# Performance work log

Hardware: AMD Instinct MI355X
Metric: run time of the kernel (lower is better)

The kernel has to match this reference:

```python
"""Hybrid bidirectional encoder trunk (2 layers), applied with shared weights to two request batches.

Each layer (post-norm, DeepNorm):  x <- LayerNorm(ALPHA * x + W_out( g_a * A(x) + g_r * R(x) ))
  one combined input projection of x gives: q/k/v for 3 dilated head groups, attention SiLU gate,
  recurrent-branch input, recurrent SiLU gate, and the two per-channel merge-gate logits.
  A: LongNet-style dilated sliding-window attention, head groups (window, dilation) = (128,1),(512,4),(2048,16),
     keys gathered by stride (residue classes), +-window/2 tokens each side, T5 relative bias (shared table),
     groups combined per head slot with weights proportional to their softmax denominators; SiLU gated; projected to D_MODEL.
  R: centred width-4 depthwise conv, then forward and backward RG-LRU scans (separate gates / Lambda), summed; SiLU gated;
     projected to D_MODEL.
Inputs : x_prompt (BATCH, SEQ, D_MODEL), x_sample (DEC_BATCH, DEC_SEQ, D_MODEL), weights.
Outputs: (y_prompt (BATCH, SEQ, D_MODEL), y_sample (DEC_BATCH, DEC_SEQ, D_MODEL)).
"""
import jax, jax.numpy as jnp
from jax import lax
import numpy as np

D_MODEL = 2048
BATCH = 1
SEQ = 8192
DEPTH = 2
DEC_BATCH = 2
DEC_SEQ = 16384

HEAD_DIM = 128
HEADS_PER_GROUP = 4
DILATED_GROUPS = ((128, 1), (512, 4), (2048, 16))
N_GROUPS = len(DILATED_GROUPS)
N_ATTN_HEADS = N_GROUPS * HEADS_PER_GROUP
D_ATTN = N_ATTN_HEADS * HEAD_DIM
D_ATTN_OUT = HEADS_PER_GROUP * HEAD_DIM
Q_BLOCK = 64
NEG_INF = -1e30
D_RNN = D_MODEL
N_RNN_BLOCKS = 16
RNN_BLOCK = D_RNN // N_RNN_BLOCKS
CONV_WIDTH = 4
CONV_LEFT = 2
LRU_C = 8.0
REL_BUCKETS = 32
REL_MAX_DIST = 1024
ALPHA = (2.0 * DEPTH) ** 0.25
BETA = (8.0 * DEPTH) ** -0.25
LN_EPS = 1e-5
SPLITS = (D_ATTN, 2 * D_ATTN, 3 * D_ATTN, 3 * D_ATTN + D_ATTN_OUT,
          3 * D_ATTN + D_ATTN_OUT + D_RNN, 3 * D_ATTN + D_ATTN_OUT + 2 * D_RNN)
N_IN = 3 * D_ATTN + D_ATTN_OUT + 2 * D_RNN + 2 * D_MODEL


def t5_bucket(rel):
    """T5 bidirectional relative-position bucket for integer offsets rel = key - query (numpy, static)."""
    nb = REL_BUCKETS // 2
    max_exact = nb // 2
    ret = (rel > 0).astype(np.int32) * nb
    n = np.abs(rel)
    large = max_exact + (np.log(np.maximum(n, max_exact) / max_exact)
                         / np.log(REL_MAX_DIST / max_exact) * (nb - max_exact)).astype(np.int32)
    large = np.minimum(large, nb - 1)
    return (ret + np.where(n < max_exact, n, large)).astype(np.int32)


def layer_norm(x, g, b):
    xf = x.astype(jnp.float32)
    mu = jnp.mean(xf, -1, keepdims=True)
    var = jnp.mean(jnp.square(xf - mu), -1, keepdims=True)
    return ((xf - mu) * lax.rsqrt(var + LN_EPS) * g + b).astype(x.dtype)


def banded_attention(q, k, v, bias_tab, half):
    """Sliding-window attention, |i-j| <= half, on sequences q,k,v: (N, L, H, E).
    bias_tab: (2*half+1, H) bias per offset. Returns o (N, L, H, E) f32 and lse (N, L, H) f32."""
    N, L, H, E = q.shape
    nb = -(-L // Q_BLOCK)
    Lp = nb * Q_BLOCK
    W = Q_BLOCK + 2 * half
    qb = jnp.pad(q, ((0, 0), (0, Lp - L), (0, 0), (0, 0))).reshape(N, nb, Q_BLOCK, H, E)
    pad_kv = ((0, 0), (half, Lp - L + half), (0, 0), (0, 0))
    idx = np.arange(nb)[:, None] * Q_BLOCK + np.arange(W)[None, :]
    kb = jnp.pad(k, pad_kv)[:, idx]
    vb = jnp.pad(v, pad_kv)[:, idx].astype(jnp.float32)
    off = np.arange(W)[None, :] - half - np.arange(Q_BLOCK)[:, None]
    kpos = idx - half
    valid = (np.abs(off) <= half)[None] & ((kpos >= 0) & (kpos < L))[:, None, :]
    bias = jnp.transpose(bias_tab[np.clip(off, -half, half) + half], (2, 0, 1)).astype(jnp.float32)
    s = jnp.einsum('nbqhe,nbkhe->nbhqk', qb, kb, preferred_element_type=jnp.float32) * (E ** -0.5)
    s = jnp.where(valid[None, :, None], s + bias[None, None], NEG_INF)
    m = jnp.max(s, -1, keepdims=True)
    p = jnp.exp(s - m)
    den = jnp.sum(p, -1, keepdims=True)
    o = jnp.einsum('nbhqk,nbkhe->nbqhe', p, vb) / jnp.transpose(den, (0, 1, 3, 2, 4))
    lse = jnp.transpose((m + jnp.log(den))[..., 0], (0, 1, 3, 2))
    return o.reshape(N, Lp, H, E)[:, :L], lse.reshape(N, Lp, H)[:, :L]


def dilated_attention(q, k, v, rel_bias):
    """q,k,v: (B, S, N_ATTN_HEADS, E). Returns (B, S, HEADS_PER_GROUP, E)."""
    B, S, _, E = q.shape
    outs, lses = [], []
    for g, (window, dil) in enumerate(DILATED_GROUPS):
        half = window // (2 * dil)
        L = S // dil
        hs = slice(g * HEADS_PER_GROUP, (g + 1) * HEADS_PER_GROUP)
        tab = rel_bias[t5_bucket(np.arange(-half, half + 1) * dil)][:, hs]

        def split(t):
            return t[:, :, hs].reshape(B, L, dil, HEADS_PER_GROUP, E).transpose(0, 2, 1, 3, 4) \
                .reshape(B * dil, L, HEADS_PER_GROUP, E)

        o, lse = banded_attention(split(q), split(k), split(v), tab, half)
        outs.append(o.reshape(B, dil, L, HEADS_PER_GROUP, E).transpose(0, 2, 1, 3, 4)
                    .reshape(B, S, HEADS_PER_GROUP, E))
        lses.append(lse.reshape(B, dil, L, HEADS_PER_GROUP).transpose(0, 2, 1, 3)
                    .reshape(B, S, HEADS_PER_GROUP))
    wts = jax.nn.softmax(jnp.stack(lses), axis=0)
    return jnp.sum(wts[..., None] * jnp.stack(outs), axis=0)


def _lin_combine(c1, c2):
    a1, b1 = c1
    a2, b2 = c2
    return a1 * a2, a2 * b1 + b2


def rglru(xc, w_gate, b_gate, lam, reverse):
    """RG-LRU over positions. xc: (B, S, D_RNN) f32; w_gate (2, NB, RB, RB); b_gate (2, NB, RB); lam (D_RNN,)."""
    B, S, _ = xc.shape
    xb = xc.reshape(B, S, N_RNN_BLOCKS, RNN_BLOCK)
    gates = jax.nn.sigmoid(jnp.einsum('bsnc,gncd->gbsnd', xb, w_gate.astype(jnp.float32))
                           + b_gate.astype(jnp.float32)[:, None, None])
    r = gates[0].reshape(B, S, D_RNN)
    i = gates[1].reshape(B, S, D_RNN)
    log_a = -LRU_C * r * jax.nn.softplus(-lam.astype(jnp.float32))
    a = jnp.exp(log_a)
    b = jnp.sqrt(-jnp.expm1(2.0 * log_a)) * (i * xc)
    _, h = lax.associative_scan(_lin_combine, (a, b), axis=1, reverse=reverse)
    return h


def encoder_layer(x, w_in, b_in, conv_w, conv_b, lru_w, lru_b, lru_lam,
                  w_attn_o, w_rnn_o, w_out, ln_g, ln_b, rel_bias):
    B, S, _ = x.shape
    z = x @ w_in + b_in
    q, k, v, ga, xr, gr, gm = jnp.split(z, SPLITS, axis=-1)
    hshape = (B, S, N_ATTN_HEADS, HEAD_DIM)
    oa = dilated_attention(q.reshape(hshape), k.reshape(hshape), v.reshape(hshape), rel_bias)
    ya = (oa.reshape(B, S, D_ATTN_OUT).astype(x.dtype) * jax.nn.silu(ga)) @ w_attn_o
    xp = jnp.pad(xr, ((0, 0), (CONV_LEFT, CONV_WIDTH - 1 - CONV_LEFT), (0, 0)))
    xc = conv_b + sum(xp[:, j:j + S] * conv_w[j] for j in range(CONV_WIDTH))
    xc = xc.astype(jnp.float32)
    h = rglru(xc, lru_w[0], lru_b[0], lru_lam[0], False) + rglru(xc, lru_w[1], lru_b[1], lru_lam[1], True)
    yr = (h.astype(x.dtype) * jax.nn.silu(gr)) @ w_rnn_o
    g = jax.nn.sigmoid(gm).reshape(B, S, 2, D_MODEL)
    out = (g[:, :, 0] * ya + g[:, :, 1] * yr) @ w_out
    return layer_norm(ALPHA * x + out, ln_g, ln_b)


def setup_inputs(seed: int = 0) -> dict:
    key = jax.random.key(seed)
    ks = jax.random.split(key, 16)
    f32 = jnp.float32
    x_prompt = jax.random.normal(ks[0], (BATCH, SEQ, D_MODEL), f32)
    x_sample = jax.random.normal(ks[1], (DEC_BATCH, DEC_SEQ, D_MODEL), f32)
    w_in = jax.random.normal(ks[2], (DEPTH, D_MODEL, N_IN), f32) * D_MODEL ** -0.5
    w_in = w_in.at[:, :, 2 * D_ATTN:3 * D_ATTN].multiply(BETA)
    b_in = 0.01 * jax.random.normal(ks[3], (DEPTH, N_IN), f32)
    conv_w = jax.random.normal(ks[4], (DEPTH, CONV_WIDTH, D_RNN), f32) * CONV_WIDTH ** -0.5
    conv_b = 0.01 * jax.random.normal(ks[5], (DEPTH, D_RNN), f32)
    lru_w = jax.random.normal(ks[6], (DEPTH, 2, 2, N_RNN_BLOCKS, RNN_BLOCK, RNN_BLOCK), f32) * RNN_BLOCK ** -0.5
    lru_b = 0.01 * jax.random.normal(ks[7], (DEPTH, 2, 2, N_RNN_BLOCKS, RNN_BLOCK), f32)
    a_c = jax.random.uniform(ks[8], (DEPTH, 2, D_RNN), f32, minval=0.9, maxval=0.999)
    s = a_c ** (1.0 / LRU_C)
    lru_lam = jnp.log(s) - jnp.log1p(-s)
    w_attn_o = jax.random.normal(ks[9], (DEPTH, D_ATTN_OUT, D_MODEL), f32) * (D_ATTN_OUT ** -0.5) * BETA
    w_rnn_o = jax.random.normal(ks[10], (DEPTH, D_RNN, D_MODEL), f32) * (D_RNN ** -0.5) * BETA
    w_out = jax.random.normal(ks[11], (DEPTH, D_MODEL, D_MODEL), f32) * (D_MODEL ** -0.5) * BETA
    ln_g = 1.0 + 0.02 * jax.random.normal(ks[12], (DEPTH, D_MODEL), f32)
    ln_b = 0.02 * jax.random.normal(ks[13], (DEPTH, D_MODEL), f32)
    rel_bias = 0.1 * jax.random.normal(ks[14], (REL_BUCKETS, N_ATTN_HEADS), f32)
    return {"x_prompt": x_prompt, "x_sample": x_sample, "w_in": w_in, "b_in": b_in,
            "conv_w": conv_w, "conv_b": conv_b, "lru_w": lru_w, "lru_b": lru_b, "lru_lam": lru_lam,
            "w_attn_o": w_attn_o, "w_rnn_o": w_rnn_o, "w_out": w_out,
            "ln_g": ln_g, "ln_b": ln_b, "rel_bias": rel_bias}


def trunk(x, w_in, b_in, conv_w, conv_b, lru_w, lru_b, lru_lam, w_attn_o, w_rnn_o, w_out, ln_g, ln_b, rel_bias):
    for l in range(DEPTH):
        x = encoder_layer(x, w_in[l], b_in[l], conv_w[l], conv_b[l], lru_w[l], lru_b[l], lru_lam[l],
                          w_attn_o[l], w_rnn_o[l], w_out[l], ln_g[l], ln_b[l], rel_bias)
    return x


def reference(x_prompt, x_sample, w_in, b_in, conv_w, conv_b, lru_w, lru_b, lru_lam,
              w_attn_o, w_rnn_o, w_out, ln_g, ln_b, rel_bias):
    y_prompt = trunk(x_prompt, w_in, b_in, conv_w, conv_b, lru_w, lru_b, lru_lam,
                     w_attn_o, w_rnn_o, w_out, ln_g, ln_b, rel_bias)
    y_sample = trunk(x_sample, w_in, b_in, conv_w, conv_b, lru_w, lru_b, lru_lam,
                     w_attn_o, w_rnn_o, w_out, ln_g, ln_b, rel_bias)
    return (y_prompt, y_sample)
```

## Files before the change

### kernel.hip

```cpp
#include <hip/hip_runtime.h>
#include <hip/hip_cooperative_groups.h>
#include <cstdio>
#include <cstdint>
namespace cg = cooperative_groups;

#define LAS __attribute__((address_space(3)))
typedef unsigned short bf16_t;
typedef short bf16x8 __attribute__((ext_vector_type(8)));
typedef short s16x4 __attribute__((ext_vector_type(4)));
typedef float f32x4 __attribute__((ext_vector_type(4)));
typedef float f32x2 __attribute__((ext_vector_type(2)));
typedef unsigned u32x4 __attribute__((ext_vector_type(4)));
typedef unsigned u32x2 __attribute__((ext_vector_type(2)));

constexpr int DM = 2048, NIN = 13312, NTOK = 40960;
constexpr int C_Q = 0, C_K = 1536, C_V = 3072, C_GA = 4608, C_XR = 5120, C_GR = 7168, C_GM = 9216;
constexpr int C_TA = 1536;
constexpr int C_M = C_XR;
constexpr float ALPHA = 1.4142135623730951f, LN_EPS = 1e-5f;
constexpr float LOG2E = 1.4426950408889634f, LN2 = 0.6931471805599453f;

constexpr size_t MiB = 1u << 20;
constexpr size_t WS_BIAS = 1 * MiB, WS_WIN = 2 * MiB, WS_WA = 106 * MiB, WS_WR = 110 * MiB, WS_WO = 126 * MiB, WS_LW = 142 * MiB,
                 WS_XB = 146 * MiB, WS_Z = 306 * MiB, WS_LSE = 930 * MiB, WS_AGG = 932 * MiB, WS_CARRY = 944 * MiB, WS_END = 950 * MiB;
constexpr int LDS_BYTES = 147456;

__device__ const unsigned char T5B[3][129] = {
{11,11,11,11,11,11,11,11,11,11,11,11,11,11,11,10,10,10,10,10,10,10,10,10,10,10,10,10,10,10,10,10,10,10,10,10,10,10,9,9,9,9,9,9,9,9,9,9,9,9,8,8,8,8,8,8,8,7,6,5,4,3,2,1,0,17,18,19,20,21,22,23,24,24,24,24,24,24,24,25,25,25,25,25,25,25,25,25,25,25,25,26,26,26,26,26,26,26,26,26,26,26,26,26,26,26,26,26,26,26,26,26,26,26,27,27,27,27,27,27,27,27,27,27,27,27,27,27,27},
{13,13,13,13,13,13,13,13,13,13,13,13,13,13,13,13,13,13,13,13,13,13,13,12,12,12,12,12,12,12,12,12,12,12,12,12,12,12,12,12,12,12,11,11,11,11,11,11,11,11,11,11,10,10,10,10,10,10,9,9,9,8,8,4,0,20,24,24,25,25,25,26,26,26,26,26,26,27,27,27,27,27,27,27,27,27,27,28,28,28,28,28,28,28,28,28,28,28,28,28,28,28,28,28,28,28,29,29,29,29,29,29,29,29,29,29,29,29,29,29,29,29,29,29,29,29,29,29,29},
{15,15,15,15,15,15,15,15,15,15,15,15,15,15,15,15,15,15,15,15,15,15,15,15,15,15,15,15,15,15,14,14,14,14,14,14,14,14,14,14,14,14,14,14,14,13,13,13,13,13,13,13,13,13,12,12,12,12,12,11,11,10,10,9,0,25,26,26,27,27,28,28,28,28,28,29,29,29,29,29,29,29,29,29,30,30,30,30,30,30,30,30,30,30,30,30,30,30,30,31,31,31,31,31,31,31,31,31,31,31,31,31,31,31,31,31,31,31,31,31,31,31,31,31,31,31,31,31,31}};

__device__ __forceinline__ unsigned cvt_pk_bf16(float lo, float hi) { unsigned r; asm volatile("v_cvt_pk_bf16_f32 %0, %1, %2" : "=v"(r) : "v"(lo), "v"(hi)); return r; }
__device__ __forceinline__ float bf_lo(unsigned u) { return __uint_as_float(u << 16); }
__device__ __forceinline__ float bf_hi(unsigned u) { return __uint_as_float(u & 0xffff0000u); }
__device__ __forceinline__ float bf1(bf16_t u) { return __uint_as_float(((unsigned)u) << 16); }
__device__ __forceinline__ float sigm(float x) { return __builtin_amdgcn_rcpf(1.0f + __expf(-x)); }
__device__ __forceinline__ float silu(float x) { return x * sigm(x); }

namespace pg8 {
constexpr int BM = 256, BK = 64, HALF = 128, HTB = HALF * BK * 2, STAGE_BYTES = 8 * HTB, NXCD = 8, WGM = 8;
__host__ __device__ __forceinline__ int lds_byte(int r, int c) { const int st = (r >> 4) * 2 + (c >> 5), rr = r & 15, cc = c & 31, ob = rr * 64 + cc * 2; return st * 1024 + (ob ^ (((ob >> 9) & 1) << 5)); }
__host__ __device__ __forceinline__ void stage_rc(int b, int& R, int& C) { const int st = b / 1024, sb = b % 1024, swz = sb ^ (((sb >> 9) & 1) << 5); R = (st >> 1) * 16 + swz / 64; C = (st & 1) * 32 + (swz % 64) / 2; }
__host__ __device__ __forceinline__ int perm32(int rho) { const int n = rho >> 4, i = rho & 15; return 8 * (i >> 2) + 4 * n + (i & 3); }

struct Unit { int pm, pn; };
struct Gemm { const bf16_t* A; const bf16_t* Bt; int M, N, K, lda; };

struct StaticOrder {
    int nM, nN, nwg, G, c;
    __host__ __device__ void init(int M, int N, int G_, int c_) { nM = M / BM; nN = N / BM; nwg = nM * nN; G = G_; c = c_; }
    __host__ __device__ bool next(int i, Unit& u) const {
        const long L = (long)i * G + c; if (L >= nwg) return false;
        int wgid = (int)L; { const int q = nwg / NXCD, r = nwg % NXCD, xcd = wgid % NXCD, off = wgid / NXCD; wgid = (xcd < r ? xcd * (q + 1) : r * (q + 1) + (xcd - r) * q) + off; }
        const int nig = WGM * nN, gid = wgid / nig, fm = gid * WGM, gsz = (nM - fm) < WGM ? (nM - fm) : WGM;
        u.pm = fm + ((wgid % nig) % gsz); u.pn = (wgid % nig) / gsz; return true;
    }
};

struct EpiIn {
    bf16_t* O; int ldc; const float* bias;
    __device__ __forceinline__ void operator()(const f32x4 (&acc)[2][2][4][2], const Unit& u, int wr, int wc, int fr, int fq) const {
        const int row0 = u.pm * BM + wr * 64 + fr; const int col0 = u.pn * BM + wc * 32 + 8 * fq;
        f32x4 bv[2][2];
#pragma unroll
        for (int bj = 0; bj < 2; ++bj)
#pragma unroll
            for (int n = 0; n < 2; ++n) bv[bj][n] = *(const f32x4*)(bias + col0 + bj * HALF + 4 * n);
#pragma unroll
        for (int ai = 0; ai < 2; ++ai)
#pragma unroll
            for (int m = 0; m < 4; ++m) { bf16_t* rowp = O + (size_t)(row0 + ai * HALF + m * 16) * ldc + col0;
#pragma unroll
                for (int bj = 0; bj < 2; ++bj) { const f32x4 v0 = acc[ai][bj][m][0] + bv[bj][0], v1 = acc[ai][bj][m][1] + bv[bj][1];
                    u32x4 w; w.x = cvt_pk_bf16(v0[0], v0[1]); w.y = cvt_pk_bf16(v0[2], v0[3]); w.z = cvt_pk_bf16(v1[0], v1[1]); w.w = cvt_pk_bf16(v1[2], v1[3]);
                    *(u32x4*)(rowp + bj * HALF) = w; } }
    }
};
struct EpiGateA {
    bf16_t* Z;
    __device__ __forceinline__ void operator()(const f32x4 (&acc)[2][2][4][2], const Unit& u, int wr, int wc, int fr, int fq) const {
        const int row0 = u.pm * BM + wr * 64 + fr; const int col0 = u.pn * BM + wc * 32 + 8 * fq;
#pragma unroll
        for (int ai = 0; ai < 2; ++ai)
#pragma unroll
            for (int m = 0; m < 4; ++m) { bf16_t* zr = Z + (size_t)(row0 + ai * HALF + m * 16) * NIN + col0;
#pragma unroll
                for (int bj = 0; bj < 2; ++bj) { const f32x4 v0 = acc[ai][bj][m][0], v1 = acc[ai][bj][m][1];
                    const u32x4 g = *(const u32x4*)(zr + C_GM + bj * HALF);
                    u32x4 w; w.x = cvt_pk_bf16(v0[0] * sigm(bf_lo(g.x)), v0[1] * sigm(bf_hi(g.x))); w.y = cvt_pk_bf16(v0[2] * sigm(bf_lo(g.y)), v0[3] * sigm(bf_hi(g.y)));
                    w.z = cvt_pk_bf16(v1[0] * sigm(bf_lo(g.z)), v1[1] * sigm(bf_hi(g.z))); w.w = cvt_pk_bf16(v1[2] * sigm(bf_lo(g.w)), v1[3] * sigm(bf_hi(g.w)));
                    *(u32x4*)(zr + C_TA + bj * HALF) = w; } }
    }
};
struct EpiGateR {
    bf16_t* Z;
    __device__ __forceinline__ void operator()(const f32x4 (&acc)[2][2][4][2], const Unit& u, int wr, int wc, int fr, int fq) const {
        const int row0 = u.pm * BM + wr * 64 + fr; const int col0 = u.pn * BM + wc * 32 + 8 * fq;
#pragma unroll
        for (int ai = 0; ai < 2; ++ai)
#pragma unroll
            for (int m = 0; m < 4; ++m) { bf16_t* zr = Z + (size_t)(row0 + ai * HALF + m * 16) * NIN + col0;
#pragma unroll
                for (int bj = 0; bj < 2; ++bj) { const f32x4 v0 = acc[ai][bj][m][0], v1 = acc[ai][bj][m][1];
                    const u32x4 g = *(const u32x4*)(zr + C_GM + DM + bj * HALF);
                    const u32x4 t = *(const u32x4*)(zr + C_TA + bj * HALF);
                    u32x4 w; w.x = cvt_pk_bf16(bf_lo(t.x) + v0[0] * sigm(bf_lo(g.x)), bf_hi(t.x) + v0[1] * sigm(bf_hi(g.x)));
                    w.y = cvt_pk_bf16(bf_lo(t.y) + v0[2] * sigm(bf_lo(g.y)), bf_hi(t.y) + v0[3] * sigm(bf_hi(g.y)));
                    w.z = cvt_pk_bf16(bf_lo(t.z) + v1[0] * sigm(bf_lo(g.z)), bf_hi(t.z) + v1[1] * sigm(bf_hi(g.z)));
                    w.w = cvt_pk_bf16(bf_lo(t.w) + v1[2] * sigm(bf_lo(g.w)), bf_hi(t.w) + v1[3] * sigm(bf_hi(g.w)));
                    *(u32x4*)(zr + C_M + bj * HALF) = w; } }
    }
};
struct EpiRes {
    const float* xinA; const float* xinB; int split; float* out;
    __device__ __forceinline__ void operator()(const f32x4 (&acc)[2][2][4][2], const Unit& u, int wr, int wc, int fr, int fq) const {
        const int row0 = u.pm * BM + wr * 64 + fr; const int col0 = u.pn * BM + wc * 32 + 8 * fq;
        const float* xb_ = (u.pm * BM < split) ? xinA : xinB - (size_t)split * DM;
#pragma unroll
        for (int ai = 0; ai < 2; ++ai)
#pragma unroll
            for (int m = 0; m < 4; ++m) { const size_t off = (size_t)(row0 + ai * HALF + m * 16) * DM + col0;
#pragma unroll
                for (int bj = 0; bj < 2; ++bj) {
                    const f32x4 x0 = *(const f32x4*)(xb_ + off + bj * HALF), x1 = *(const f32x4*)(xb_ + off + bj * HALF + 4);
                    const f32x4 o0 = x0 * ALPHA + acc[ai][bj][m][0], o1 = x1 * ALPHA + acc[ai][bj][m][1];
                    *(f32x4*)(out + off + bj * HALF) = o0; *(f32x4*)(out + off + bj * HALF + 4) = o1; } }
    }
};

template <class Epi>
__device__ __forceinline__ void gemm_phase(LAS unsigned char* lds, const Gemm g, const StaticOrder& S, const Epi& E) {
    int tid = threadIdx.x; asm volatile("" : "+v"(tid));
    const int wid = __builtin_amdgcn_readfirstlane(tid >> 6), lane = tid & 63, wr = wid >> 2, wc = wid & 3, fr = lane & 15, fq = lane >> 4;
    const int K = g.K, nt = K / BK, lda = g.lda;
    unsigned voffA[2], voffB[2];
#pragma unroll
    for (int i = 0; i < 2; ++i) { int R, C; stage_rc(tid * 16 + i * 8192, R, C); const int Rb = (R & ~31) + perm32(R & 31);
        voffA[i] = (unsigned)(R * lda + C) * 2u; voffB[i] = (unsigned)(Rb * K + C) * 2u; }
    const size_t kstep = (size_t)(BK * 2);
    const size_t hstepA = (size_t)HALF * lda * 2, hstepB = (size_t)HALF * K * 2;
    const size_t tstepA = 2 * hstepA, tstepB = 2 * hstepB;
    const unsigned ldsw = (unsigned)wid * 1024u;
    const int aoff = lds_byte(wr * 64 + fr, fq * 8), boff = lds_byte(wc * 32 + fr, fq * 8);
#define PG8_SA(b, h) (((b) * 2 + (h)) * HTB)
#define PG8_SB(b, h) ((4 + (b) * 2 + (h)) * HTB)
#define PG8_STAGE(bufoff, gbase, voff) do { _Pragma("unroll") for (int _i = 0; _i < 2; ++_i) \
        __builtin_amdgcn_global_load_lds((const unsigned*)((const char*)(gbase) + (voff)[_i]), (LAS unsigned*)(lds + (bufoff) + ldsw + _i * 8192), 16, 0, 0); } while (0)
#define PG8_LDA(dst, b, h) do { _Pragma("unroll") for (int m = 0; m < 4; ++m) _Pragma("unroll") for (int k = 0; k < 2; ++k) dst[m][k] = *(const LAS bf16x8*)(lds + PG8_SA(b, h) + aoff + m * 2048 + k * 1024); } while (0)
#define PG8_LDB(dst, b, h) do { _Pragma("unroll") for (int n = 0; n < 2; ++n) _Pragma("unroll") for (int k = 0; k < 2; ++k) dst[n][k] = *(const LAS bf16x8*)(lds + PG8_SB(b, h) + boff + n * 2048 + k * 1024); } while (0)
#define PG8_MMA(ai, bj, At, Bt) do { __builtin_amdgcn_s_setprio(1); _Pragma("unroll") for (int m = 0; m < 4; ++m) _Pragma("unroll") for (int n = 0; n < 2; ++n) _Pragma("unroll") for (int k = 0; k < 2; ++k) \
        acc[ai][bj][m][n] = __builtin_amdgcn_mfma_f32_16x16x32_bf16(Bt[n][k], At[m][k], acc[ai][bj][m][n], 0, 0, 0); __builtin_amdgcn_s_setprio(0); } while (0)
#define PG8_WAIT_V(n) asm volatile("s_waitcnt vmcnt(" #n ")" ::: "memory")
#define PG8_WAIT_L(n) asm volatile("s_waitcnt lgkmcnt(" #n ")" ::: "memory")
#define PG8_BAR __builtin_amdgcn_s_barrier()
#define PG8_SCHED __builtin_amdgcn_sched_barrier(0)
    Unit cur, nxt; int ui = 0;
    if (!S.next(0, cur)) return;
    f32x4 acc[2][2][4][2];
#pragma unroll
    for (int a = 0; a < 2; ++a)
#pragma unroll
        for (int b = 0; b < 2; ++b)
#pragma unroll
            for (int m = 0; m < 4; ++m)
#pragma unroll
                for (int n = 0; n < 2; ++n) acc[a][b][m][n] = (f32x4){0.f, 0.f, 0.f, 0.f};
    bf16x8 At[4][2], B0[2][2], B1[2][2];
    const char* cA = (const char*)g.A + (size_t)cur.pm * tstepA; const char* cB = (const char*)g.Bt + (size_t)cur.pn * tstepB;
    PG8_STAGE(PG8_SB(0, 0), cB, voffB); PG8_STAGE(PG8_SB(0, 1), cB + hstepB, voffB); PG8_STAGE(PG8_SA(0, 0), cA, voffA); PG8_STAGE(PG8_SA(0, 1), cA + hstepA, voffA);
    if (wr == 1) PG8_BAR;
    PG8_WAIT_V(2); PG8_BAR;
    PG8_STAGE(PG8_SB(1, 0), cB + kstep, voffB); PG8_STAGE(PG8_SA(1, 0), cA + kstep, voffA); PG8_STAGE(PG8_SB(1, 1), cB + hstepB + kstep, voffB);
    PG8_WAIT_V(6); PG8_BAR;
    for (;;) {
        const bool has_next = S.next(ui + 1, nxt);
        const char* nA = has_next ? (const char*)g.A + (size_t)nxt.pm * tstepA : cA; const char* nB = has_next ? (const char*)g.Bt + (size_t)nxt.pn * tstepB : cB;
        for (int t = 0; t < nt; t += 2) {
            const bool last = (t == nt - 2);
            const char* a1 = cA + (size_t)(t + 1) * kstep;
            const char* a2 = last ? nA : cA + (size_t)(t + 2) * kstep; const char* b2 = last ? nB : cB + (size_t)(t + 2) * kstep;
            const char* a3 = a2 + kstep; const char* b3 = b2 + kstep;
            PG8_LDB(B0, 0, 0); PG8_LDB(B1, 0, 1); PG8_SCHED; PG8_LDA(At, 0, 0); PG8_STAGE(PG8_SA(1, 1), a1 + hstepA, voffA);
            PG8_WAIT_V(8); PG8_WAIT_L(0); PG8_BAR; PG8_MMA(0, 0, At, B0); PG8_MMA(0, 1, At, B1); PG8_BAR; PG8_SCHED;
            PG8_LDA(At, 0, 1); PG8_STAGE(PG8_SB(0, 0), b2, voffB); PG8_STAGE(PG8_SB(0, 1), b2 + hstepB, voffB); PG8_STAGE(PG8_SA(0, 0), a2, voffA);
            PG8_WAIT_V(8); PG8_WAIT_L(0); PG8_BAR; PG8_MMA(1, 0, At, B0); PG8_MMA(1, 1, At, B1); PG8_BAR; PG8_SCHED;
            PG8_LDB(B0, 1, 0); PG8_LDB(B1, 1, 1); PG8_SCHED; PG8_LDA(At, 1, 0); PG8_STAGE(PG8_SA(0, 1), a2 + hstepA, voffA);
            PG8_WAIT_V(8); PG8_WAIT_L(0); PG8_BAR; PG8_MMA(0, 0, At, B0); PG8_MMA(0, 1, At, B1); PG8_BAR; PG8_SCHED;
            PG8_LDA(At, 1, 1); PG8_STAGE(PG8_SB(1, 0), b3, voffB); PG8_STAGE(PG8_SB(1, 1), b3 + hstepB, voffB); PG8_STAGE(PG8_SA(1, 0), a3, voffA);
            PG8_WAIT_V(8); PG8_WAIT_L(0); PG8_BAR; PG8_MMA(1, 0, At, B0); PG8_MMA(1, 1, At, B1); PG8_BAR; PG8_SCHED;
        }
        if (wr == 0) PG8_BAR;
        E(acc, cur, wr, wc, fr, fq);
        if (!has_next) break;
#pragma unroll
        for (int a = 0; a < 2; ++a)
#pragma unroll
            for (int b = 0; b < 2; ++b)
#pragma unroll
                for (int m = 0; m < 4; ++m)
#pragma unroll
                    for (int n = 0; n < 2; ++n) acc[a][b][m][n] = (f32x4){0.f, 0.f, 0.f, 0.f};
        cur = nxt; cA = nA; cB = nB; ++ui;
        if (wr == 1) PG8_BAR;
    }
    PG8_WAIT_V(0);
    PG8_BAR;
#undef PG8_SA
#undef PG8_SB
#undef PG8_STAGE
#undef PG8_LDA
#undef PG8_LDB
#undef PG8_MMA
#undef PG8_WAIT_V
#undef PG8_WAIT_L
#undef PG8_BAR
#undef PG8_SCHED
}
}

__device__ __forceinline__ unsigned f2bf(float f) { unsigned u = __builtin_bit_cast(unsigned, f); return (u + 0x7fffu + ((u >> 16) & 1u)) >> 16; }
__device__ __forceinline__ unsigned pk2(float lo, float hi) { return f2bf(lo) | (f2bf(hi) << 16); }
__device__ __forceinline__ void p0_transpose_item(const float* W, int K, int N, bf16_t* WT, LAS float* scr, int item, int lane) {
    const int nblk = N / 32, kb = item / nblk, nb = item % nblk, k0 = 64 * kb, n0 = 32 * nb;
#pragma unroll 8
    for (int i = 0; i < 32; ++i) { const int kk = 2 * i + (lane >> 5); scr[kk * 33 + (lane & 31)] = W[(size_t)(k0 + kk) * N + n0 + (lane & 31)]; }
    asm volatile("s_waitcnt lgkmcnt(0)" ::: "memory");
    const int c = lane & 7;
#pragma unroll
    for (int j = 0; j < 4; ++j) { const int n = (lane >> 3) + 8 * j; const LAS float* s = scr + (8 * c) * 33 + n;
        u32x4 o; o.x = pk2(s[0 * 33], s[1 * 33]); o.y = pk2(s[2 * 33], s[3 * 33]); o.z = pk2(s[4 * 33], s[5 * 33]); o.w = pk2(s[6 * 33], s[7 * 33]);
        *(u32x4*)(WT + (size_t)(n0 + n) * K + k0 + 8 * c) = o; }
    asm volatile("s_waitcnt lgkmcnt(0)" ::: "memory");
}

constexpr int KVS = 272;
constexpr int LDS_K = 0, LDS_V = 256 * KVS, LDS_SB = 2 * 256 * KVS;
__device__ __forceinline__ void attn_phase(LAS unsigned char* lds, bf16_t* Z, int S, float* lse, const float* biasTab, int bid, int G) {
    int tid = threadIdx.x; asm volatile("" : "+v"(tid));
    const int lane = tid & 63, w = __builtin_amdgcn_readfirstlane(tid >> 6), l15 = lane & 15, quad = lane >> 4;
    const int nunits = 12 * (S >> 7);
    for (int u = bid; u < nunits; u += G) {
        const int hd = u % 12, rest = u / 12, g = hd >> 2, dsh = 2 * g;
        const int Lsub = S >> dsh, cpr = Lsub >> 7, r = rest / cpr, jc = rest - r * cpr, j0 = jc << 7;
        {
            const int c = tid & 15, rbase = tid >> 4;
            u32x4 kk[8], vv[8];
#pragma unroll
            for (int it = 0; it < 8; ++it) { const int i = rbase + 32 * it, j = j0 - 64 + i; const bool ok = (j >= 0) && (j < Lsub);
                const int jcl = ok ? j : 0; const bf16_t* p = Z + ((size_t)((jcl << dsh) + r)) * NIN + hd * 128 + c * 8;
                u32x4 a = *(const u32x4*)(p + C_K), b = *(const u32x4*)(p + C_V);
                if (!ok) { a = (u32x4){0u, 0u, 0u, 0u}; b = a; }
                kk[it] = a; vv[it] = b; }
#pragma unroll
            for (int it = 0; it < 8; ++it) { const int i = rbase + 32 * it;
                *(LAS u32x4*)(lds + LDS_K + i * KVS + c * 16) = kk[it]; *(LAS u32x4*)(lds + LDS_V + i * KVS + c * 16) = vv[it]; }
            if (tid < 129) ((LAS float*)(lds + LDS_SB))[tid] = biasTab[hd * 129 + tid];
        }
        const int jq = j0 + 16 * w + l15; const size_t tokq = ((size_t)jq << dsh) + r;
        bf16_t* qrow = Z + tokq * NIN + hd * 128;
        bf16x8 qf[4];
#pragma unroll
        for (int ks = 0; ks < 4; ++ks) qf[ks] = *(const bf16x8*)(qrow + ks * 32 + quad * 8);
        __syncthreads();
        f32x4 sacc[9];
        const LAS unsigned char* kbase = lds + LDS_K + (16 * w + l15) * KVS + quad * 16;
#pragma unroll
        for (int kt = 0; kt < 9; ++kt) { f32x4 a4 = (f32x4){0.f, 0.f, 0.f, 0.f};
#pragma unroll
            for (int ks = 0; ks < 4; ++ks) { const bf16x8 a = *(const LAS bf16x8*)(kbase + kt * 16 * KVS + ks * 64); a4 = __builtin_amdgcn_mfma_f32_16x16x32_bf16(a, qf[ks], a4, 0, 0, 0); }
            sacc[kt] = a4; }
        const float sc = 0.08838834764831845f * LOG2E;
        const LAS float* sb = (const LAS float*)(lds + LDS_SB);
        float mx = -1e30f;
#pragma unroll
        for (int kt = 0; kt < 9; ++kt)
#pragma unroll
            for (int i = 0; i < 4; ++i) { const int c = 16 * kt + 4 * quad + i, o64 = c - l15, jk = j0 + 16 * w - 64 + c;
                const bool valid = (o64 >= 0) && (o64 <= 128) && (jk >= 0) && (jk < Lsub);
                const int oc = o64 < 0 ? 0 : (o64 > 128 ? 128 : o64);
                const float s = valid ? (sacc[kt][i] * sc + sb[oc]) : -1e30f;
                sacc[kt][i] = s; mx = fmaxf(mx, s); }
        mx = fmaxf(mx, __shfl_xor(mx, 16)); mx = fmaxf(mx, __shfl_xor(mx, 32));
        float den = 0.f;
#pragma unroll
        for (int kt = 0; kt < 9; ++kt)
#pragma unroll
            for (int i = 0; i < 4; ++i) { const float p = __builtin_amdgcn_exp2f(sacc[kt][i] - mx); sacc[kt][i] = p; den += p; }
        den += __shfl_xor(den, 16); den += __shfl_xor(den, 32);
        bf16x8 pb[5];
#pragma unroll
        for (int s = 0; s < 5; ++s) { const f32x4 lo = sacc[2 * s]; const f32x4 hi = (2 * s + 1 < 9) ? sacc[(2 * s + 1 < 9) ? 2 * s + 1 : 8] : (f32x4){0.f, 0.f, 0.f, 0.f};
            u32x4 pk; pk.x = cvt_pk_bf16(lo[0], lo[1]); pk.y = cvt_pk_bf16(lo[2], lo[3]); pk.z = cvt_pk_bf16(hi[0], hi[1]); pk.w = cvt_pk_bf16(hi[2], hi[3]);
            pb[s] = __builtin_bit_cast(bf16x8, pk); }
        f32x4 oacc[8];
        const LAS unsigned char* vbase = lds + LDS_V + (16 * w + 4 * quad + (l15 >> 2)) * KVS + (l15 & 3) * 8;
#pragma unroll
        for (int dt = 0; dt < 8; ++dt) { f32x4 o4 = (f32x4){0.f, 0.f, 0.f, 0.f};
#pragma unroll
            for (int s = 0; s < 5; ++s) {
                const s16x4 lo = __builtin_bit_cast(s16x4, __builtin_amdgcn_ds_read_tr16_b64_v4i16((LAS s16x4*)(vbase + (s * 32) * KVS + dt * 32)));
                s16x4 hi = (s16x4){0, 0, 0, 0};
                if (s < 4) hi = __builtin_bit_cast(s16x4, __builtin_amdgcn_ds_read_tr16_b64_v4i16((LAS s16x4*)(vbase + (s * 32 + 16) * KVS + dt * 32)));
                const bf16x8 a = (bf16x8){lo[0], lo[1], lo[2], lo[3], hi[0], hi[1], hi[2], hi[3]};
                o4 = __builtin_amdgcn_mfma_f32_16x16x32_bf16(a, pb[s], o4, 0, 0, 0); }
            oacc[dt] = o4; }
        const float inv = 1.0f / den;
#pragma unroll
        for (int dt = 0; dt < 8; ++dt) { u32x2 o2; o2.x = cvt_pk_bf16(oacc[dt][0] * inv, oacc[dt][1] * inv); o2.y = cvt_pk_bf16(oacc[dt][2] * inv, oacc[dt][3] * inv);
            *(u32x2*)(qrow + 16 * dt + 4 * quad) = o2; }
        if (quad == 0) lse[tokq * 12 + hd] = (mx + __log2f(den)) * LN2;
        __syncthreads();
    }
}

__device__ __forceinline__ void combine_phase(bf16_t* Z, int S, const float* lse, int bid, int G) {
    int tid = threadIdx.x; asm volatile("" : "+v"(tid));
    const int lane = tid & 63, gw = bid * 8 + (tid >> 6), NGW = G * 8;
    const int h = lane >> 4, dc = lane & 15;
    for (int row = gw; row < S; row += NGW) {
        bf16_t* zr = Z + (size_t)row * NIN;
        const float l0 = lse[(size_t)row * 12 + h], l1 = lse[(size_t)row * 12 + 4 + h], l2 = lse[(size_t)row * 12 + 8 + h];
        const float m = fmaxf(l0, fmaxf(l1, l2));
        float e0 = __expf(l0 - m), e1 = __expf(l1 - m), e2 = __expf(l2 - m); const float inv = 1.0f / (e0 + e1 + e2); e0 *= inv; e1 *= inv; e2 *= inv;
        const u32x4 a = *(const u32x4*)(zr + (0 + h) * 128 + dc * 8), b = *(const u32x4*)(zr + (4 + h) * 128 + dc * 8), c = *(const u32x4*)(zr + (8 + h) * 128 + dc * 8);
        const u32x4 ga = *(const u32x4*)(zr + C_GA + h * 128 + dc * 8);
        u32x4 o;
#define CMB(f) o.f = cvt_pk_bf16((e0 * bf_lo(a.f) + e1 * bf_lo(b.f) + e2 * bf_lo(c.f)) * silu(bf_lo(ga.f)), (e0 * bf_hi(a.f) + e1 * bf_hi(b.f) + e2 * bf_hi(c.f)) * silu(bf_hi(ga.f)))
        CMB(x); CMB(y); CMB(z); CMB(w);
#undef CMB
        *(u32x4*)(zr + C_GA + h * 128 + dc * 8) = o;
    }
}

constexpr int XCF_STRIDE = 132, LDS_XCF = 0, LDS_XCB = 64 * XCF_STRIDE * 4, LDS_CW = LDS_XCB + 64 * KVS;
__device__ __forceinline__ float sigm2(float x) { return __builtin_amdgcn_rcpf(1.0f + __builtin_amdgcn_exp2f(x * -LOG2E)); }
template <int PASS>
__device__ __forceinline__ void lru_phase(LAS unsigned char* lds, bf16_t* Z, int S, const float* convw, const float* convb, const bf16_t* LWt, const float* lrub, const float* lam,
                                          f32x2* __restrict__ AGG, const float* __restrict__ CARRY, int bid, int G) {
    int tid = threadIdx.x; asm volatile("" : "+v"(tid));
    const int lane = tid & 63, w = __builtin_amdgcn_readfirstlane(tid >> 6), l15 = lane & 15, quad = lane >> 4;
    LAS float* xcf = (LAS float*)(lds + LDS_XCF);
    LAS float* cw = (LAS float*)(lds + LDS_CW);
    const int nb16 = G >> 4, n = bid & 15, cfirst = bid >> 4, NC = S >> 6;
    if (cfirst >= nb16) return;
    const int chl = 16 * w + l15, ch = n * 128 + chl;
    for (int i = tid; i < 5 * 128; i += 512) { const int j = i >> 7, ci = i & 127; cw[i] = (j < 4) ? convw[j * DM + n * 128 + ci] : convb[n * 128 + ci]; }
    bf16x8 bw[2][2][4]; float br[2], bi[2], k8[2];
#pragma unroll
    for (int dir = 0; dir < 2; ++dir) {
#pragma unroll
        for (int gt = 0; gt < 2; ++gt)
#pragma unroll
            for (int ks = 0; ks < 4; ++ks) bw[dir][gt][ks] = *(const bf16x8*)(LWt + ((size_t)(((dir * 2 + gt) * 16 + n) * 128 + chl)) * 128 + ks * 32 + quad * 8);
        br[dir] = lrub[((dir * 2 + 0) * 16 + n) * 128 + chl]; bi[dir] = lrub[((dir * 2 + 1) * 16 + n) * 128 + chl];
        k8[dir] = -8.0f * LOG2E * log1pf(__expf(-lam[dir * DM + ch]));
    }
    __syncthreads();
    for (int c = cfirst; c < NC; c += nb16) {
        const int t0 = c * 64;
#pragma unroll
        for (int k = 0; k < 2; ++k) { const int item = tid + 512 * k, tt = item >> 4, cc = item & 15;
            f32x4 x0 = *(const LAS f32x4*)(cw + 4 * 128 + cc * 8), x1 = *(const LAS f32x4*)(cw + 4 * 128 + cc * 8 + 4);
#pragma unroll
            for (int j = 0; j < 4; ++j) { const int row = t0 + tt + j - 2;
                if (row >= 0 && row < S) { const u32x4 x = *(const u32x4*)(Z + (size_t)row * NIN + C_XR + n * 128 + cc * 8);
                    const f32x4 w0 = *(const LAS f32x4*)(cw + j * 128 + cc * 8), w1 = *(const LAS f32x4*)(cw + j * 128 + cc * 8 + 4);
                    x0[0] += bf_lo(x.x) * w0[0]; x0[1] += bf_hi(x.x) * w0[1]; x0[2] += bf_lo(x.y) * w0[2]; x0[3] += bf_hi(x.y) * w0[3];
                    x1[0] += bf_lo(x.z) * w1[0]; x1[1] += bf_hi(x.z) * w1[1]; x1[2] += bf_lo(x.w) * w1[2]; x1[3] += bf_hi(x.w) * w1[3]; } }
            *(LAS f32x4*)(xcf + tt * XCF_STRIDE + cc * 8) = x0; *(LAS f32x4*)(xcf + tt * XCF_STRIDE + cc * 8 + 4) = x1;
            u32x4 pk; pk.x = cvt_pk_bf16(x0[0], x0[1]); pk.y = cvt_pk_bf16(x0[2], x0[3]); pk.z = cvt_pk_bf16(x1[0], x1[1]); pk.w = cvt_pk_bf16(x1[2], x1[3]);
            *(LAS u32x4*)(lds + LDS_XCB + (16 * ((tt >> 2) & 3) + 4 * (tt >> 4) + (tt & 3)) * KVS + cc * 16) = pk; }
        __syncthreads();
        float hsum[4][4];
#pragma unroll
        for (int dir = 0; dir < 2; ++dir) {
            f32x4 ga[2][4];
#pragma unroll
            for (int mt = 0; mt < 4; ++mt) { ga[0][mt] = (f32x4){0.f, 0.f, 0.f, 0.f}; ga[1][mt] = (f32x4){0.f, 0.f, 0.f, 0.f};
#pragma unroll
                for (int ks = 0; ks < 4; ++ks) { const bf16x8 a = *(const LAS bf16x8*)(lds + LDS_XCB + (16 * mt + l15) * KVS + ks * 64 + quad * 16);
                    ga[0][mt] = __builtin_amdgcn_mfma_f32_16x16x32_bf16(a, bw[dir][0][ks], ga[0][mt], 0, 0, 0);
                    ga[1][mt] = __builtin_amdgcn_mfma_f32_16x16x32_bf16(a, bw[dir][1][ks], ga[1][mt], 0, 0, 0); } }
            float av[4][4], bv[4][4];
#pragma unroll
            for (int mt = 0; mt < 4; ++mt)
#pragma unroll
                for (int i = 0; i < 4; ++i) { const float rg = sigm2(ga[0][mt][i] + br[dir]), ig = sigm2(ga[1][mt][i] + bi[dir]);
                    const float xcv = xcf[(16 * quad + 4 * mt + i) * XCF_STRIDE + chl];
                    const float av_ = __builtin_amdgcn_exp2f(k8[dir] * rg);
                    av[mt][i] = av_; bv[mt][i] = __builtin_amdgcn_sqrtf(fmaxf(1.0f - av_ * av_, 0.f)) * (ig * xcv); }
            float H = 0.f, Ptot = 1.f;
            if (PASS == 1) H = CARRY[(size_t)(c * 2 + dir) * DM + ch];
            if (dir == 0) {
                float As = 1.f, Bs = 0.f;
#pragma unroll
                for (int mt = 0; mt < 4; ++mt)
#pragma unroll
                    for (int i = 0; i < 4; ++i) { Bs = av[mt][i] * Bs + bv[mt][i]; As *= av[mt][i]; }
                float Ap = __shfl_up(As, 16), Bp = __shfl_up(Bs, 16); if (quad >= 1) { Bs = As * Bp + Bs; As = Ap * As; }
                Ap = __shfl_up(As, 32); Bp = __shfl_up(Bs, 32); if (quad >= 2) { Bs = As * Bp + Bs; As = Ap * As; }
                float Ae = __shfl_up(As, 16), Be = __shfl_up(Bs, 16); if (quad == 0) { Ae = 1.f; Be = 0.f; }
                const float At = __shfl(As, 48 + l15), Bt = __shfl(Bs, 48 + l15);
                float h = Ae * H + Be; H = At * H + Bt; Ptot = At;
#pragma unroll
                for (int mt = 0; mt < 4; ++mt)
#pragma unroll
                    for (int i = 0; i < 4; ++i) { h = av[mt][i] * h + bv[mt][i]; hsum[mt][i] = h; }
            } else {
                float As = 1.f, Bs = 0.f;
#pragma unroll
                for (int mt = 3; mt >= 0; --mt)
#pragma unroll
                    for (int i = 3; i >= 0; --i) { Bs = av[mt][i] * Bs + bv[mt][i]; As *= av[mt][i]; }
                float Ap = __shfl_down(As, 16), Bp = __shfl_down(Bs, 16); if (quad <= 2) { Bs = As * Bp + Bs; As = Ap * As; }
                Ap = __shfl_down(As, 32); Bp = __shfl_down(Bs, 32); if (quad <= 1) { Bs = As * Bp + Bs; As = Ap * As; }
                float Ae = __shfl_down(As, 16), Be = __shfl_down(Bs, 16); if (quad == 3) { Ae = 1.f; Be = 0.f; }
                const float At = __shfl(As, l15), Bt = __shfl(Bs, l15);
                float h = Ae * H + Be; H = At * H + Bt; Ptot = At;
#pragma unroll
                for (int mt = 3; mt >= 0; --mt)
#pragma unroll
                    for (int i = 3; i >= 0; --i) { h = av[mt][i] * h + bv[mt][i]; hsum[mt][i] += h; }
            }
            if (PASS == 0) { if (quad == 0) AGG[(size_t)(c * 2 + dir) * DM + ch] = (f32x2){Ptot, H}; }
        }
        if (PASS == 1) {
            __syncthreads();
#pragma unroll
            for (int mt = 0; mt < 4; ++mt)
#pragma unroll
                for (int i = 0; i < 4; ++i) xcf[(16 * quad + 4 * mt + i) * XCF_STRIDE + chl] = hsum[mt][i];
            __syncthreads();
#pragma unroll
            for (int k = 0; k < 2; ++k) { const int item = tid + 512 * k, tt = item >> 4, cc = item & 15;
                const f32x4 h0 = *(const LAS f32x4*)(xcf + tt * XCF_STRIDE + cc * 8), h1 = *(const LAS f32x4*)(xcf + tt * XCF_STRIDE + cc * 8 + 4);
                bf16_t* p = Z + (size_t)(t0 + tt) * NIN + C_GR + n * 128 + cc * 8;
                const u32x4 g = *(const u32x4*)p;
                u32x4 o; o.x = cvt_pk_bf16(h0[0] * silu(bf_lo(g.x)), h0[1] * silu(bf_hi(g.x))); o.y = cvt_pk_bf16(h0[2] * silu(bf_lo(g.y)), h0[3] * silu(bf_hi(g.y)));
                o.z = cvt_pk_bf16(h1[0] * silu(bf_lo(g.z)), h1[1] * silu(bf_hi(g.z))); o.w = cvt_pk_bf16(h1[2] * silu(bf_lo(g.w)), h1[3] * silu(bf_hi(g.w)));
                *(u32x4*)p = o; }
        }
        __syncthreads();
    }
}

__device__ __forceinline__ void carry_phase(LAS unsigned char* lds, const f32x2* __restrict__ AGG, float* __restrict__ CARRY, int S, int bid, int G) {
    int tid = threadIdx.x; asm volatile("" : "+v"(tid));
    const int NC = S >> 6, SEG = NC >> 4, seg = tid >> 5, cl = tid & 31;
    LAS f32x2* sagg = (LAS f32x2*)lds;
    for (int cb = bid; cb < (2 * DM) / 32; cb += G) {
        const int chain = cb * 32 + cl, dir = chain >> 11, ch = chain & (DM - 1);
        float Ae[16], Be[16]; float A = 1.f, B = 0.f;
#pragma unroll
        for (int k = 0; k < 16; ++k) { Ae[k] = A; Be[k] = B;
            if (k < SEG) { const int p = seg * SEG + k, c = dir ? (NC - 1 - p) : p; const f32x2 ab = AGG[(size_t)(c * 2 + dir) * DM + ch]; B = ab.x * B + ab.y; A = ab.x * A; } }
        sagg[seg * 32 + cl] = (f32x2){A, B};
        __syncthreads();
        float h = 0.f;
        for (int s2 = 0; s2 < seg; ++s2) { const f32x2 ab = sagg[s2 * 32 + cl]; h = ab.x * h + ab.y; }
#pragma unroll
        for (int k = 0; k < 16; ++k) if (k < SEG) { const int p = seg * SEG + k, c = dir ? (NC - 1 - p) : p; CARRY[(size_t)(c * 2 + dir) * DM + ch] = Ae[k] * h + Be[k]; }
        __syncthreads();
    }
}

__device__ __forceinline__ void ln_phase(float* io, bf16_t* xb, int S, const float* lng, const float* lnb, int bid, int G) {
    int tid = threadIdx.x; asm volatile("" : "+v"(tid));
    const int lane = tid & 63, gw = bid * 8 + (tid >> 6), NGW = G * 8;
    f32x4 gv[8], bv[8];
#pragma unroll
    for (int j = 0; j < 8; ++j) { gv[j] = ((const f32x4*)lng)[lane + 64 * j]; bv[j] = ((const f32x4*)lnb)[lane + 64 * j]; }
    for (int row = gw; row < S; row += NGW) {
        f32x4* p = (f32x4*)(io + (size_t)row * DM);
        f32x4 v[8]; float s = 0.f;
#pragma unroll
        for (int j = 0; j < 8; ++j) { v[j] = p[lane + 64 * j]; s += (v[j][0] + v[j][1]) + (v[j][2] + v[j][3]); }
#pragma unroll
        for (int o = 1; o < 64; o <<= 1) s += __shfl_xor(s, o);
        const float mean = s * (1.0f / DM); float q = 0.f;
#pragma unroll
        for (int j = 0; j < 8; ++j) { v[j] = v[j] - mean; q += (v[j][0] * v[j][0] + v[j][1] * v[j][1]) + (v[j][2] * v[j][2] + v[j][3] * v[j][3]); }
#pragma unroll
        for (int o = 1; o < 64; o <<= 1) q += __shfl_xor(q, o);
        const float rstd = 1.0f / sqrtf(q * (1.0f / DM) + LN_EPS);
#pragma unroll
        for (int j = 0; j < 8; ++j) { const f32x4 y = v[j] * rstd * gv[j] + bv[j]; p[lane + 64 * j] = y;
            if (xb) { u32x2 o2; o2.x = cvt_pk_bf16(y[0], y[1]); o2.y = cvt_pk_bf16(y[2], y[3]); ((u32x2*)(xb + (size_t)row * DM))[lane + 64 * j] = o2; } }
    }
}


#define XB_TMO      128
#define XB_XCNT(j)  (256  + 64 * (j))
#define XB_XSUB(j)  (1280 + 64 * (j))
#define XB_XGEN(j)  (2304 + 64 * (j))
#define XB_TOP      3328
#define XB_TOPGEN   3392
#define XCD_BAR_WORDS 3456
#define XB_SPIN_CAP (1u << 22)
__device__ __forceinline__ unsigned xb_ld(unsigned* p)              { return __hip_atomic_load(p, __ATOMIC_RELAXED, __HIP_MEMORY_SCOPE_AGENT); }
__device__ __forceinline__ unsigned xb_add(unsigned* p, unsigned v) { return __hip_atomic_fetch_add(p, v, __ATOMIC_RELAXED, __HIP_MEMORY_SCOPE_AGENT); }
__device__ __forceinline__ unsigned xb_xcc_id() { return (unsigned)__builtin_amdgcn_s_getreg((3 << 11) | 20) & 0xFu; }
#define XB_SPIN(cond, bar) do { unsigned _sp = 0; while (cond) { __builtin_amdgcn_s_sleep(1); \
    if ((++_sp & 255u) == 0u) { if (xb_ld(&(bar)[XB_TMO])) break; if (_sp > XB_SPIN_CAP) { atomicAdd(&(bar)[XB_TMO], 1u); break; } } } } while (0)
struct XcdBarrier { unsigned* bar; unsigned x; volatile LAS unsigned* st; };
__device__ __forceinline__ XcdBarrier xcd_barrier_post(unsigned* bar, volatile LAS unsigned* st) {
    XcdBarrier b; b.bar = bar; b.x = xb_xcc_id(); b.st = st;
    if (threadIdx.x == 0) (void)xb_add(&bar[XB_XCNT(b.x)], 1u);
    return b;
}
__device__ __forceinline__ void xcd_barrier_complete(unsigned* bar, unsigned x, unsigned& nloc, unsigned& nx) {
    const unsigned G = gridDim.x * gridDim.y * gridDim.z;
    unsigned sum, cnt, mine, sp = 0u;
    for (;;) {
        sum = 0u; cnt = 0u; mine = 0u;
#pragma unroll
        for (unsigned j = 0; j < 16; ++j) { const unsigned c = xb_ld(&bar[XB_XCNT(j)]); sum += c; cnt += (c > 0u) ? 1u : 0u; mine = (j == x) ? c : mine; }
        if (sum == G) break;
        __builtin_amdgcn_s_sleep(1);
        if ((++sp & 255u) == 0u) { if (xb_ld(&bar[XB_TMO])) break; if (sp > XB_SPIN_CAP) { atomicAdd(&bar[XB_TMO], 1u); break; } }
    }
    nloc = mine > 0u ? mine : 1u; nx = cnt > 0u ? cnt : 1u;
}
__device__ __forceinline__ void xcd_barrier(const XcdBarrier& b) {
    asm volatile("s_waitcnt vmcnt(0)" ::: "memory");
    __syncthreads();
    if (threadIdx.x == 0) {
        unsigned* bar = b.bar;
        __builtin_amdgcn_s_waitcnt(0);
        unsigned nloc = b.st[0], nx = b.st[1];
        if (nloc == 0u) { xcd_barrier_complete(bar, b.x, nloc, nx); b.st[0] = nloc; b.st[1] = nx; }
        const unsigned old = xb_add(&bar[XB_XSUB(b.x)], 1u);
        const unsigned gen = old / nloc;
        if (old + 1u == (gen + 1u) * nloc) {
            __builtin_amdgcn_fence(__ATOMIC_RELEASE, "agent");
            asm volatile("s_waitcnt vmcnt(0)" ::: "memory");
            const unsigned og = xb_add(&bar[XB_TOP], 1u);
            const unsigned tg = og / nx;
            if (og + 1u == (tg + 1u) * nx) xb_add(&bar[XB_TOPGEN], 1u);
            else XB_SPIN(xb_ld(&bar[XB_TOPGEN]) == tg, bar);
            __builtin_amdgcn_fence(__ATOMIC_ACQUIRE, "agent");
            xb_add(&bar[XB_XGEN(b.x)], 1u);
            asm volatile("s_waitcnt vmcnt(0)" ::: "memory");
        } else {
            XB_SPIN(xb_ld(&bar[XB_XGEN(b.x)]) == gen, bar);
            __builtin_amdgcn_fence(__ATOMIC_ACQUIRE, "agent");
            asm volatile("s_waitcnt vmcnt(0)" ::: "memory");
        }
    }
    __syncthreads();
}

struct Args { const float* in[15]; float* out; unsigned char* ws; };

__global__ void __launch_bounds__(512, 2) fwd_kernel(Args a) {
    extern __shared__ __attribute__((aligned(16))) unsigned char lds_raw[];
    LAS unsigned char* lds = (LAS unsigned char*)lds_raw;
    cg::grid_group grid = cg::this_grid();
    const int tid = threadIdx.x, lane = tid & 63, wave = __builtin_amdgcn_readfirstlane(tid >> 6);
    const int G = gridDim.x, bid = blockIdx.x;
    const int gw = bid * 8 + wave, NGW = G * 8;
    unsigned char* ws = a.ws;
    float* biasTab = (float*)(ws + WS_BIAS);
    bf16_t* WIN = (bf16_t*)(ws + WS_WIN); bf16_t* WA = (bf16_t*)(ws + WS_WA); bf16_t* WR = (bf16_t*)(ws + WS_WR); bf16_t* WO = (bf16_t*)(ws + WS_WO); bf16_t* LW = (bf16_t*)(ws + WS_LW);
    bf16_t* XB = (bf16_t*)(ws + WS_XB); bf16_t* Z = (bf16_t*)(ws + WS_Z);
    float* LSE = (float*)(ws + WS_LSE); f32x2* AGG = (f32x2*)(ws + WS_AGG); float* CARRY = (float*)(ws + WS_CARRY);

    unsigned* barw = (unsigned*)ws;
    volatile LAS unsigned* bst = (volatile LAS unsigned*)(lds + LDS_BYTES - 64);
    if (bid == 0) { for (int i = tid; i < XCD_BAR_WORDS; i += 512) __hip_atomic_store(barw + i, 0u, __ATOMIC_RELAXED, __HIP_MEMORY_SCOPE_AGENT); }
    if (tid == 0) { bst[0] = 0u; bst[1] = 0u; }
    {
        LAS float* scr = (LAS float*)(lds + wave * 16384);
        constexpr int I_IN = (DM / 64) * (NIN / 32), I_A = (512 / 64) * (DM / 32), I_R = (DM / 64) * (DM / 32), I_L = 2 * 4;
        constexpr int NITEMS = 2 * I_IN + 2 * I_A + 4 * I_R + 128 * I_L;
        for (int it = gw; it < NITEMS; it += NGW) {
            int r = it;
            if (r < 2 * I_IN) { const int l = r / I_IN; p0_transpose_item(a.in[2] + (size_t)l * DM * NIN, DM, NIN, WIN + (size_t)l * NIN * DM, scr, r % I_IN, lane); continue; } r -= 2 * I_IN;
            if (r < 2 * I_A) { const int l = r / I_A; p0_transpose_item(a.in[9] + (size_t)l * 512 * DM, 512, DM, WA + (size_t)l * DM * 512, scr, r % I_A, lane); continue; } r -= 2 * I_A;
            if (r < 2 * I_R) { const int l = r / I_R; p0_transpose_item(a.in[10] + (size_t)l * DM * DM, DM, DM, WR + (size_t)l * DM * DM, scr, r % I_R, lane); continue; } r -= 2 * I_R;
            if (r < 2 * I_R) { const int l = r / I_R; p0_transpose_item(a.in[11] + (size_t)l * DM * DM, DM, DM, WO + (size_t)l * DM * DM, scr, r % I_R, lane); continue; } r -= 2 * I_R;
            { const int mtx = r / I_L; p0_transpose_item(a.in[6] + (size_t)mtx * 16384, 128, 128, LW + (size_t)mtx * 16384, scr, r % I_L, lane); }
        }
        const int gt = bid * 512 + tid, GT = G * 512;
        for (int i = gt; i < NTOK * (DM / 8); i += GT) {
            const size_t e = (size_t)i * 8; const float* src = (e < (size_t)8192 * DM) ? (a.in[0] + e) : (a.in[1] + (e - (size_t)8192 * DM));
            const f32x4 x0 = *(const f32x4*)src, x1 = *(const f32x4*)(src + 4);
            u32x4 o; o.x = cvt_pk_bf16(x0[0], x0[1]); o.y = cvt_pk_bf16(x0[2], x0[3]); o.z = cvt_pk_bf16(x1[0], x1[1]); o.w = cvt_pk_bf16(x1[2], x1[3]);
            *(u32x4*)(XB + e) = o;
        }
        for (int i = gt; i < 12 * 129; i += GT) { const int hd = i / 129, k = i % 129; biasTab[i] = a.in[14][(int)T5B[hd >> 2][k] * 12 + hd] * LOG2E; }
    }
    __threadfence();
    grid.sync();
    const XcdBarrier xbar = xcd_barrier_post(barw, bst);
// ... 63 lines not shown
```

Before: 8.115 ms.

## Double-buffer LRU conv input via async global-to-LDS loads and prefetch gates

The RG-LRU phase now stages each 64-token chunk of the recurrent input (plus halo rows) into LDS with global_load_lds, double-buffered so the next chunk's load overlaps the current chunk's scan. The SiLU gate values and carry states for pass 1 are loaded before the scan instead of after it, hiding their latency. Barriers are replaced with a custom LDS-only wait-plus-barrier macro. The cost is extra LDS use and subtler synchronisation, with vmcnt waits placed explicitly.

Result: faster. 7.876 ms (-2.9%).

```diff
diff --git a/kernel.hip b/kernel.hip
--- a/kernel.hip
+++ b/kernel.hip
@@ -36,6 +36,7 @@
 __device__ __forceinline__ float bf1(bf16_t u) { return __uint_as_float(((unsigned)u) << 16); }
 __device__ __forceinline__ float sigm(float x) { return __builtin_amdgcn_rcpf(1.0f + __expf(-x)); }
 __device__ __forceinline__ float silu(float x) { return x * sigm(x); }
+#define LBAR() do { asm volatile("s_waitcnt lgkmcnt(0)" ::: "memory"); __builtin_amdgcn_s_barrier(); asm volatile("" ::: "memory"); } while (0)
 
 namespace pg8 {
 constexpr int BM = 256, BK = 64, HALF = 128, HTB = HALF * BK * 2, STAGE_BYTES = 8 * HTB, NXCD = 8, WGM = 8;
@@ -332,7 +333,8 @@
     }
 }
 
-constexpr int XCF_STRIDE = 132, LDS_XCF = 0, LDS_XCB = 64 * XCF_STRIDE * 4, LDS_CW = LDS_XCB + 64 * KVS;
+constexpr int XCF_STRIDE = 132, LDS_XCF = 0, LDS_XCB = 64 * XCF_STRIDE * 4, LDS_CW = LDS_XCB + 64 * KVS, LDS_RAW = 54272, RAW_BYTES = 68 * 256;
+static_assert(LDS_CW + 5 * 128 * 4 <= LDS_RAW && LDS_RAW + 2 * RAW_BYTES <= 131072, "LRU LDS map");
 __device__ __forceinline__ float sigm2(float x) { return __builtin_amdgcn_rcpf(1.0f + __builtin_amdgcn_exp2f(x * -LOG2E)); }
 template <int PASS>
 __device__ __forceinline__ void lru_phase(LAS unsigned char* lds, bf16_t* Z, int S, const float* convw, const float* convb, const bf16_t* LWt, const float* lrub, const float* lam,
@@ -356,21 +358,37 @@
         k8[dir] = -8.0f * LOG2E * log1pf(__expf(-lam[dir * DM + ch]));
     }
     __syncthreads();
+#define LRU_DMA(cx, buf) do { _Pragma("unroll") for (int q_ = 0; q_ < 3; ++q_) { const int q = w + 8 * q_; if (q < 17) { const int idx = q * 64 + lane, rr = idx >> 4, cc_ = idx & 15; \
+        int t_ = (cx) * 64 + rr - 2; t_ = t_ < 0 ? 0 : (t_ >= S ? S - 1 : t_); \
+        __builtin_amdgcn_global_load_lds((const unsigned*)(Z + (size_t)t_ * NIN + C_XR + n * 128 + cc_ * 8), (LAS unsigned*)(lds + LDS_RAW + (buf) * RAW_BYTES + q * 1024), 16, 0, 0); } } } while (0)
+    int buf = 0;
+    if (cfirst < NC) LRU_DMA(cfirst, 0);
     for (int c = cfirst; c < NC; c += nb16) {
         const int t0 = c * 64;
+        asm volatile("s_waitcnt vmcnt(0)" ::: "memory");
+        LBAR();
+        const LAS unsigned char* raw = lds + LDS_RAW + buf * RAW_BYTES;
 #pragma unroll
         for (int k = 0; k < 2; ++k) { const int item = tid + 512 * k, tt = item >> 4, cc = item & 15;
             f32x4 x0 = *(const LAS f32x4*)(cw + 4 * 128 + cc * 8), x1 = *(const LAS f32x4*)(cw + 4 * 128 + cc * 8 + 4);
 #pragma unroll
             for (int j = 0; j < 4; ++j) { const int row = t0 + tt + j - 2;
-                if (row >= 0 && row < S) { const u32x4 x = *(const u32x4*)(Z + (size_t)row * NIN + C_XR + n * 128 + cc * 8);
+                if (row >= 0 && row < S) { const u32x4 x = *(const LAS u32x4*)(raw + (tt + j) * 256 + cc * 16);
                     const f32x4 w0 = *(const LAS f32x4*)(cw + j * 128 + cc * 8), w1 = *(const LAS f32x4*)(cw + j * 128 + cc * 8 + 4);
                     x0[0] += bf_lo(x.x) * w0[0]; x0[1] += bf_hi(x.x) * w0[1]; x0[2] += bf_lo(x.y) * w0[2]; x0[3] += bf_hi(x.y) * w0[3];
                     x1[0] += bf_lo(x.z) * w1[0]; x1[1] += bf_hi(x.z) * w1[1]; x1[2] += bf_lo(x.w) * w1[2]; x1[3] += bf_hi(x.w) * w1[3]; } }
             *(LAS f32x4*)(xcf + tt * XCF_STRIDE + cc * 8) = x0; *(LAS f32x4*)(xcf + tt * XCF_STRIDE + cc * 8 + 4) = x1;
             u32x4 pk; pk.x = cvt_pk_bf16(x0[0], x0[1]); pk.y = cvt_pk_bf16(x0[2], x0[3]); pk.z = cvt_pk_bf16(x1[0], x1[1]); pk.w = cvt_pk_bf16(x1[2], x1[3]);
             *(LAS u32x4*)(lds + LDS_XCB + (16 * ((tt >> 2) & 3) + 4 * (tt >> 4) + (tt & 3)) * KVS + cc * 16) = pk; }
-        __syncthreads();
+        LBAR();
+        buf ^= 1;
+        if (c + nb16 < NC) LRU_DMA(c + nb16, buf);
+        u32x4 gpre[2]; float hpre[2] = {0.f, 0.f};
+        if (PASS == 1) {
+#pragma unroll
+            for (int k = 0; k < 2; ++k) { const int item = tid + 512 * k, tt = item >> 4, cc = item & 15; gpre[k] = *(const u32x4*)(Z + (size_t)(t0 + tt) * NIN + C_GR + n * 128 + cc * 8); }
+            hpre[0] = CARRY[(size_t)(c * 2 + 0) * DM + ch]; hpre[1] = CARRY[(size_t)(c * 2 + 1) * DM + ch];
+        }
         float hsum[4][4];
 #pragma unroll
         for (int dir = 0; dir < 2; ++dir) {
@@ -390,7 +408,7 @@
                     const float av_ = __builtin_amdgcn_exp2f(k8[dir] * rg);
                     av[mt][i] = av_; bv[mt][i] = __builtin_amdgcn_sqrtf(fmaxf(1.0f - av_ * av_, 0.f)) * (ig * xcv); }
             float H = 0.f, Ptot = 1.f;
-            if (PASS == 1) H = CARRY[(size_t)(c * 2 + dir) * DM + ch];
+            if (PASS == 1) H = hpre[dir];
             if (dir == 0) {
                 float As = 1.f, Bs = 0.f;
 #pragma unroll
@@ -425,22 +443,22 @@
             if (PASS == 0) { if (quad == 0) AGG[(size_t)(c * 2 + dir) * DM + ch] = (f32x2){Ptot, H}; }
         }
         if (PASS == 1) {
-            __syncthreads();
+            LBAR();
 #pragma unroll
             for (int mt = 0; mt < 4; ++mt)
 #pragma unroll
                 for (int i = 0; i < 4; ++i) xcf[(16 * quad + 4 * mt + i) * XCF_STRIDE + chl] = hsum[mt][i];
-            __syncthreads();
+            LBAR();
 #pragma unroll
             for (int k = 0; k < 2; ++k) { const int item = tid + 512 * k, tt = item >> 4, cc = item & 15;
                 const f32x4 h0 = *(const LAS f32x4*)(xcf + tt * XCF_STRIDE + cc * 8), h1 = *(const LAS f32x4*)(xcf + tt * XCF_STRIDE + cc * 8 + 4);
                 bf16_t* p = Z + (size_t)(t0 + tt) * NIN + C_GR + n * 128 + cc * 8;
-                const u32x4 g = *(const u32x4*)p;
+                const u32x4 g = gpre[k];
                 u32x4 o; o.x = cvt_pk_bf16(h0[0] * silu(bf_lo(g.x)), h0[1] * silu(bf_hi(g.x))); o.y = cvt_pk_bf16(h0[2] * silu(bf_lo(g.y)), h0[3] * silu(bf_hi(g.y)));
                 o.z = cvt_pk_bf16(h1[0] * silu(bf_lo(g.z)), h1[1] * silu(bf_hi(g.z))); o.w = cvt_pk_bf16(h1[2] * silu(bf_lo(g.w)), h1[3] * silu(bf_hi(g.w)));
                 *(u32x4*)p = o; }
         }
-        __syncthreads();
+        LBAR();
     }
 }
 
```
